# Kernel optimization log

Hardware: AMD Instinct MI355X
Metric: run time of the kernel (lower is better)

## Reference

```python
"""Hybrid interleaved decoder trunk: 4 pre-norm residual layers alternating two token mixers.

Layer i uses token mixer (i mod 2) on its own:
  mixer 0 (layers 0, 2): LFM2-style short gated convolution
      y = W_out( B * conv3( C * X ) ),  [B | C | X] = W_in h   (causal depthwise width-3 conv)
  mixer 1 (layers 1, 3): chunked gMLP spatial gating unit
      [u | v] = W_in h,  v <- LayerNorm(v),  y = W_out( u * (W_s v + b) )
      W_s: per channel group, a 128x128 lower-triangular position-mixing matrix applied inside
      each 128-position chunk (causal within a chunk, no cross-chunk mixing).
Every layer then applies a dense SwiGLU channel mixer and a Gemma-3n style per-layer input
embedding: h += sigmoid(W_g RMSNorm(h)) * (W_p p[i]). A final RMSNorm closes the trunk.

Inputs:  x (BATCH, SEQ, D_MODEL) float32, p (DEPTH, BATCH, SEQ, 256) float32, plus weights.
Output:  (BATCH, SEQ, D_MODEL).
"""
import jax, jax.numpy as jnp
from jax import lax
import numpy as np

D_MODEL = 1024
BATCH = 8
SEQ = 2048
DEPTH = 4

N_MIXERS = 2
N_CONV_LAYERS = (DEPTH + 1) // 2
N_SG_LAYERS = DEPTH // 2
CONV_WIDTH = 3
SG_WIDTH = D_MODEL
SG_GROUPS = 8
SG_GROUP_DIM = SG_WIDTH // SG_GROUPS
CHUNK = 128
D_FF = int(-(-(8 * D_MODEL // 3) // 256) * 256) if (8 * D_MODEL) % 3 == 0 else ((8 * D_MODEL // 3) // 256 + 1) * 256
PLE_DIM = 256
RMS_EPS = 1e-6
LN_EPS = 1e-5


def rms_norm(x, g):
    xf = x.astype(jnp.float32)
    var = jnp.mean(xf * xf, axis=-1, keepdims=True)
    return (xf * lax.rsqrt(var + RMS_EPS)).astype(x.dtype) * g


def layer_norm(x, g, b):
    xf = x.astype(jnp.float32)
    mu = jnp.mean(xf, axis=-1, keepdims=True)
    xc = xf - mu
    var = jnp.mean(xc * xc, axis=-1, keepdims=True)
    return (xc * lax.rsqrt(var + LN_EPS)).astype(x.dtype) * g + b


def causal_depthwise_conv(z, w_conv):
    return lax.conv_general_dilated(
        z, w_conv[:, None, :], window_strides=(1,), padding=[(CONV_WIDTH - 1, 0)],
        dimension_numbers=("NWC", "WIO", "NWC"), feature_group_count=z.shape[-1])


def short_conv_mixer(h, w_in, w_conv, w_out):
    bcx = h @ w_in
    b_gate, c_gate, xx = jnp.split(bcx, 3, axis=-1)
    y = causal_depthwise_conv(c_gate * xx, w_conv)
    return (b_gate * y) @ w_out


def spatial_gating_mixer(h, w_in, v_gain, v_bias, w_s, b_s, w_out):
    bsz, s, _ = h.shape
    u, v = jnp.split(h @ w_in, 2, axis=-1)
    v = layer_norm(v, v_gain, v_bias)
    n_chunks = s // CHUNK
    v = v.reshape(bsz, n_chunks, CHUNK, SG_GROUPS, SG_GROUP_DIM)
    causal = jnp.tril(jnp.ones((CHUNK, CHUNK), dtype=bool))
    w_masked = jnp.where(causal[None], w_s, jnp.zeros_like(w_s))
    mixed = jnp.einsum("gts,bcsgd->bctgd", w_masked, v) + b_s.T[:, :, None]
    y = u * mixed.reshape(bsz, s, SG_WIDTH)
    return y @ w_out


def swiglu_ffn(h, w_gate, w_up, w_down):
    return (jax.nn.silu(h @ w_gate) * (h @ w_up)) @ w_down


def setup_inputs(seed: int = 0) -> dict:
    key = jax.random.key(seed)
    ks = jax.random.split(key, 24)
    f32 = jnp.float32
    D = D_MODEL

    def nrm(k, shape, scale):
        return jax.random.normal(k, shape, f32) * scale

    def gain(k, shape):
        return 1.0 + 0.02 * jax.random.normal(k, shape, f32)

    causal = np.tril(np.ones((CHUNK, CHUNK), dtype=np.float32))
    return {
        "x": nrm(ks[0], (BATCH, SEQ, D), 1.0),
        "p": nrm(ks[1], (DEPTH, BATCH, SEQ, PLE_DIM), 1.0),
        "mix_norm": gain(ks[2], (DEPTH, D)),
        "conv_w_in": nrm(ks[3], (N_CONV_LAYERS, D, 3 * D), D ** -0.5),
        "conv_w": nrm(ks[4], (N_CONV_LAYERS, CONV_WIDTH, D), CONV_WIDTH ** -0.5),
        "conv_w_out": nrm(ks[5], (N_CONV_LAYERS, D, D), D ** -0.5),
        "sg_w_in": nrm(ks[6], (N_SG_LAYERS, D, 2 * SG_WIDTH), D ** -0.5),
        "sg_v_gain": gain(ks[7], (N_SG_LAYERS, SG_WIDTH)),
        "sg_v_bias": nrm(ks[8], (N_SG_LAYERS, SG_WIDTH), 0.02),
        "sg_w_spatial": nrm(ks[9], (N_SG_LAYERS, SG_GROUPS, CHUNK, CHUNK), 0.5 * CHUNK ** -0.5) * causal,
        "sg_b_spatial": gain(ks[10], (N_SG_LAYERS, SG_GROUPS, CHUNK)),
        "sg_w_out": nrm(ks[11], (N_SG_LAYERS, SG_WIDTH, D), SG_WIDTH ** -0.5),
        "ffn_norm": gain(ks[12], (DEPTH, D)),
        "ffn_w_gate": nrm(ks[13], (DEPTH, D, D_FF), D ** -0.5),
        "ffn_w_up": nrm(ks[14], (DEPTH, D, D_FF), D ** -0.5),
        "ffn_w_down": nrm(ks[15], (DEPTH, D_FF, D), D_FF ** -0.5),
        "ple_norm": gain(ks[16], (DEPTH, D)),
        "ple_w_gate": nrm(ks[17], (DEPTH, D, D), D ** -0.5),
        "ple_w_proj": nrm(ks[18], (DEPTH, PLE_DIM, D), 0.5 * PLE_DIM ** -0.5),
        "final_norm": gain(ks[19], (D,)),
    }


def reference(x, p, mix_norm, conv_w_in, conv_w, conv_w_out, sg_w_in, sg_v_gain, sg_v_bias,
              sg_w_spatial, sg_b_spatial, sg_w_out, ffn_norm, ffn_w_gate, ffn_w_up, ffn_w_down,
              ple_norm, ple_w_gate, ple_w_proj, final_norm):
    h = x
    for i in range(DEPTH):
        j = i // N_MIXERS
        hn = rms_norm(h, mix_norm[i])
        if i % N_MIXERS == 0:
            mix = short_conv_mixer(hn, conv_w_in[j], conv_w[j], conv_w_out[j])
        else:
            mix = spatial_gating_mixer(hn, sg_w_in[j], sg_v_gain[j], sg_v_bias[j],
                                       sg_w_spatial[j], sg_b_spatial[j], sg_w_out[j])
        h = h + mix
        h = h + swiglu_ffn(rms_norm(h, ffn_norm[i]), ffn_w_gate[i], ffn_w_up[i], ffn_w_down[i])
        gate = jax.nn.sigmoid(rms_norm(h, ple_norm[i]) @ ple_w_gate[i])
        h = h + gate * (p[i] @ ple_w_proj[i])
    return rms_norm(h, final_norm)
```

## Files before the change

### kernel.hip

```cpp
#include <hip/hip_runtime.h>
#include <hip/hip_cooperative_groups.h>
#include <cstdio>
#include <cstdint>
#include <type_traits>
namespace cg = cooperative_groups;

namespace pg8 {
#define PG8_LAS __attribute__((address_space(3)))
typedef unsigned short bf16_t;
typedef short bf16x8 __attribute__((ext_vector_type(8)));
typedef float f32x4 __attribute__((ext_vector_type(4)));
typedef unsigned u32x4 __attribute__((ext_vector_type(4)));
constexpr int BM = 256, BK = 64, HALF = 128, HTB = HALF * BK * 2  , STAGE_BYTES = 8 * HTB, NXCD = 8, WGM = 8;

__host__ __device__ __forceinline__ int lds_byte(int r, int c) { const int st = (r >> 4) * 2 + (c >> 5), rr = r & 15, cc = c & 31, ob = rr * 64 + cc * 2; return st * 1024 + (ob ^ (((ob >> 9) & 1) << 5)); }
__host__ __device__ __forceinline__ void stage_rc(int b, int& R, int& C) { const int st = b / 1024, sb = b % 1024, swz = sb ^ (((sb >> 9) & 1) << 5); R = (st >> 1) * 16 + swz / 64; C = (st & 1) * 32 + (swz % 64) / 2; }
__host__ __device__ __forceinline__ int perm32(int rho) { const int n = rho >> 4, i = rho & 15; return 8 * (i >> 2) + 4 * n + (i & 3); }

struct Unit { int pm, pn; };
struct Gemm { const bf16_t* A; const bf16_t* Bt; int M, N, K; };

struct StaticOrder {
    int nM, nN, nwg, G, c;
    __host__ __device__ void init(int M, int N, int G_, int c_) { nM = M / BM; nN = N / BM; nwg = nM * nN; G = G_; c = c_; }
    __host__ __device__ bool next(int i, Unit& u) const {
        const long L = (long)i * G + c; if (L >= nwg) return false;
        int wgid = (int)L; { const int q = nwg / NXCD, r = nwg % NXCD, xcd = wgid % NXCD, off = wgid / NXCD; wgid = (xcd < r ? xcd * (q + 1) : r * (q + 1) + (xcd - r) * q) + off; }
        const int nig = WGM * nN, gid = wgid / nig, fm = gid * WGM, gsz = (nM - fm) < WGM ? (nM - fm) : WGM;
        u.pm = fm + ((wgid % nig) % gsz); u.pn = (wgid % nig) / gsz; return true;
    }
    __device__ __forceinline__ void a_ready(const Unit&) const {}
    __device__ __forceinline__ void done(const Unit&) const {}
};

__device__ __forceinline__ unsigned cvt_pk_bf16(float lo, float hi) { unsigned r; asm volatile("v_cvt_pk_bf16_f32 %0, %1, %2" : "=v"(r) : "v"(lo), "v"(hi)); return r; }
typedef float f32x2 __attribute__((ext_vector_type(2)));
typedef unsigned u32x2 __attribute__((ext_vector_type(2)));
enum { MODE_CONV_IN = 0, MODE_SG_IN = 1, MODE_FFN_UP = 2, MODE_RES = 3, MODE_PLE = 4, MODE_PROJ = 5, MODE_NOP = 6 };
__device__ __forceinline__ float bflo(unsigned u) { return __uint_as_float(u << 16); }
__device__ __forceinline__ float bfhi(unsigned u) { return __uint_as_float(u & 0xffff0000u); }
__device__ __forceinline__ float sigm(float z) { return __builtin_amdgcn_rcpf(1.0f + __builtin_amdgcn_exp2f(z * -1.4426950408889634f)); }
constexpr int EPI_P_OFF = 131072 + 4096;
constexpr size_t EW_ST0 = 1u << 20, EW_ST1 = 2u << 20, EW_VST = 3u << 20, EW_HB0 = 142u << 20, EW_HB1 = 174u << 20, EW_PROJ = 206u << 20, EW_R = 238u << 20;
#ifndef EPI_GRP
#define EPI_GRP 2
#endif
#ifndef WT_STORES
#define WT_STORES 1
#endif
__device__ __forceinline__ void st16(bf16_t* base, unsigned elem_off, u32x4 w) {
#if WT_STORES
    __builtin_amdgcn_raw_buffer_store_b128(w, __builtin_amdgcn_make_buffer_rsrc(base, 0, 0x10000000, 0x00020000), elem_off * 2u, 0, 16);
#else
    *(u32x4*)(base + elem_off) = w;
#endif
}
struct Epi {
    static constexpr int GRP = EPI_GRP;
    static constexpr bool PERM = true, AFTER_DRAIN = false;
    int mode, sb;
    unsigned char* ws;
    __device__ __forceinline__ bool uses_rs() const { return mode == MODE_CONV_IN || mode == MODE_SG_IN || mode == MODE_FFN_UP || mode == MODE_PLE; }
    __device__ __forceinline__ void load_sv(const Unit& u, int wr, int fr, f32x4 (&sv)[8]) const {
        const float* stats_in = (const float*)(ws + (sb ? EW_ST1 : EW_ST0)); const int row0 = u.pm * BM + wr * 64 + fr;
#pragma unroll
        for (int i = 0; i < 8; ++i) sv[i] = *(const f32x4*)(stats_in + (size_t)(row0 + (i >> 2) * HALF + (i & 3) * 16) * 4);
    }
    static __device__ __forceinline__ void reduce_sv(const f32x4 (&sv)[8], float (&rsv)[8]) {
#pragma unroll
        for (int i = 0; i < 8; ++i) rsv[i] = __builtin_amdgcn_rsqf(((sv[i][0] + sv[i][1]) + (sv[i][2] + sv[i][3])) * (1.0f / 1024.0f) + 1e-6f);
    }
    __device__ __forceinline__ void operator()(f32x4 (&acc)[2][2][4][2], const Unit& u, const Unit& nxt, bool has_next, float (&rsv)[8], int wr, int wc, int fr, int fq, PG8_LAS unsigned char* lds) const {
        const int row0 = u.pm * BM + wr * 64 + fr;
        const int cl = wc * 32 + 8 * fq;
        const int md = mode;
        bf16_t* o0 = (bf16_t*)(ws + EW_R); bf16_t* o1 = (bf16_t*)(ws + EW_R + (32u << 20));
        if (md == MODE_RES || md == MODE_PLE) {
            const bf16_t* hc = (const bf16_t*)(ws + (sb ? EW_HB1 : EW_HB0)); bf16_t* hn = (bf16_t*)(ws + (sb ? EW_HB0 : EW_HB1)); const bf16_t* proj = (const bf16_t*)(ws + EW_PROJ);
            PG8_LAS float* P = (PG8_LAS float*)(lds + EPI_P_OFF);
            auto run = [&](auto grp_c, auto ple_c) { constexpr int GRPL = decltype(grp_c)::value; constexpr bool ISPLE = decltype(ple_c)::value;
#pragma unroll
            for (int gi = 0; gi < 8; gi += GRPL) {
                u32x4 hv[GRPL][2], pv[GRPL][2];
#pragma unroll
                for (int mm = 0; mm < GRPL; ++mm)
#pragma unroll
                    for (int bj = 0; bj < 2; ++bj) { const int ai = (gi + mm) >> 2, m = (gi + mm) & 3; const size_t off = (size_t)(row0 + ai * HALF + m * 16) * 1024 + u.pn * 256 + bj * HALF + cl;
                        hv[mm][bj] = *(const u32x4*)(hc + off); if (ISPLE) pv[mm][bj] = *(const u32x4*)(proj + off); }
#pragma unroll
                for (int mm = 0; mm < GRPL; ++mm) { const int ai = (gi + mm) >> 2, m = (gi + mm) & 3; const float rs = rsv[gi + mm]; float q = 0.f;
#pragma unroll
                    for (int bj = 0; bj < 2; ++bj) { const size_t off = (size_t)(row0 + ai * HALF + m * 16) * 1024 + u.pn * 256 + bj * HALF + cl;
                        f32x4 d0 = acc[ai][bj][m][0], d1 = acc[ai][bj][m][1];
                        if (ISPLE) { const u32x4 pw = pv[mm][bj];
                            d0 = (f32x4){sigm(d0[0] * rs) * bflo(pw.x), sigm(d0[1] * rs) * bfhi(pw.x), sigm(d0[2] * rs) * bflo(pw.y), sigm(d0[3] * rs) * bfhi(pw.y)};
                            d1 = (f32x4){sigm(d1[0] * rs) * bflo(pw.z), sigm(d1[1] * rs) * bfhi(pw.z), sigm(d1[2] * rs) * bflo(pw.w), sigm(d1[3] * rs) * bfhi(pw.w)}; }
                        const u32x4 hw = hv[mm][bj];
                        const f32x4 h0 = (f32x4){bflo(hw.x), bfhi(hw.x), bflo(hw.y), bfhi(hw.y)} + d0, h1 = (f32x4){bflo(hw.z), bfhi(hw.z), bflo(hw.w), bfhi(hw.w)} + d1;
                        q += ((h0[0] * h0[0] + h0[1] * h0[1]) + (h0[2] * h0[2] + h0[3] * h0[3])) + ((h1[0] * h1[0] + h1[1] * h1[1]) + (h1[2] * h1[2] + h1[3] * h1[3]));
                        u32x4 w; w.x = cvt_pk_bf16(h0[0], h0[1]); w.y = cvt_pk_bf16(h0[2], h0[3]); w.z = cvt_pk_bf16(h1[0], h1[1]); w.w = cvt_pk_bf16(h1[2], h1[3]);
                        st16(hn, (unsigned)off, w); }
                    q += __shfl_xor(q, 16); q += __shfl_xor(q, 32);
                    if (fq == 0) P[(ai * HALF + wr * 64 + m * 16 + fr) * 4 + wc] = q; }
                asm volatile("" ::: "memory");
            }
            };
            if (md == MODE_PLE) run(std::integral_constant<int, 4>{}, std::integral_constant<bool, true>{}); else run(std::integral_constant<int, 4>{}, std::integral_constant<bool, false>{});
            asm volatile("s_waitcnt lgkmcnt(0)" ::: "memory"); __builtin_amdgcn_s_barrier(); asm volatile("" ::: "memory");
            { int t = threadIdx.x; asm volatile("" : "+v"(t));
              if (t < 256) { const f32x4 p = *(const PG8_LAS f32x4*)(P + t * 4); ((float*)(ws + (sb ? EW_ST0 : EW_ST1)))[(size_t)(u.pm * BM + t) * 4 + u.pn] = (p[0] + p[1]) + (p[2] + p[3]); } }
            return;
        }
        f32x4 svn[8]; load_sv(has_next ? nxt : u, wr, fr, svn);
#pragma unroll
        for (int ai = 0; ai < 2; ++ai)
#pragma unroll
            for (int m = 0; m < 4; ++m) {
                const int row = row0 + ai * HALF + m * 16;
                const float rs = rsv[ai * 4 + m];
                if (md == MODE_CONV_IN) {
                    if (u.pn < 8) {
                        const f32x4 v0 = (acc[ai][0][m][0] * rs) * (acc[ai][1][m][0] * rs), v1 = (acc[ai][0][m][1] * rs) * (acc[ai][1][m][1] * rs);
                        u32x4 w; w.x = cvt_pk_bf16(v0[0], v0[1]); w.y = cvt_pk_bf16(v0[2], v0[3]); w.z = cvt_pk_bf16(v1[0], v1[1]); w.w = cvt_pk_bf16(v1[2], v1[3]);
                        st16(o1, (unsigned)(row * 1024 + u.pn * 128 + cl), w);
                    } else {
#pragma unroll
                        for (int bj = 0; bj < 2; ++bj) { const f32x4 v0 = acc[ai][bj][m][0] * rs, v1 = acc[ai][bj][m][1] * rs;
                            u32x4 w; w.x = cvt_pk_bf16(v0[0], v0[1]); w.y = cvt_pk_bf16(v0[2], v0[3]); w.z = cvt_pk_bf16(v1[0], v1[1]); w.w = cvt_pk_bf16(v1[2], v1[3]);
                            st16(o0, (unsigned)(row * 1024 + (u.pn - 8) * 256 + bj * HALF + cl), w); }
                    }
                } else if (md == MODE_SG_IN) {
                    bf16_t* dstb = (u.pn < 4 ? o0 : o1);
                    float s = 0.f, q = 0.f;
#pragma unroll
                    for (int bj = 0; bj < 2; ++bj) { const f32x4 v0 = acc[ai][bj][m][0] * rs, v1 = acc[ai][bj][m][1] * rs;
                        s += ((v0[0] + v0[1]) + (v0[2] + v0[3])) + ((v1[0] + v1[1]) + (v1[2] + v1[3]));
                        q += ((v0[0] * v0[0] + v0[1] * v0[1]) + (v0[2] * v0[2] + v0[3] * v0[3])) + ((v1[0] * v1[0] + v1[1] * v1[1]) + (v1[2] * v1[2] + v1[3] * v1[3]));
                        u32x4 w; w.x = cvt_pk_bf16(v0[0], v0[1]); w.y = cvt_pk_bf16(v0[2], v0[3]); w.z = cvt_pk_bf16(v1[0], v1[1]); w.w = cvt_pk_bf16(v1[2], v1[3]);
                        st16(dstb, (unsigned)(row * 1024 + (u.pn & 3) * 256 + cl + bj * HALF), w); }
                    if (u.pn >= 4) {
                        s += __shfl_xor(s, 16); s += __shfl_xor(s, 32); q += __shfl_xor(q, 16); q += __shfl_xor(q, 32);
                        if (fq == 0) *(f32x2*)((float*)(ws + EW_VST) + ((size_t)row * 16 + (u.pn - 4) * 4 + wc) * 2) = (f32x2){s, q};
                    }
                } else if (md == MODE_FFN_UP) {
                    const f32x2 rs2 = (f32x2){rs, rs}, nl2 = (f32x2){rs * -1.4426950408889634f, rs * -1.4426950408889634f};
                    unsigned wv[4];
#pragma unroll
                    for (int n = 0; n < 2; ++n)
#pragma unroll
                        for (int h = 0; h < 2; ++h) { const f32x2 ga = (f32x2){acc[ai][0][m][n][2 * h], acc[ai][0][m][n][2 * h + 1]}, ua = (f32x2){acc[ai][1][m][n][2 * h], acc[ai][1][m][n][2 * h + 1]};
                            const f32x2 g = ga * rs2, up = ua * rs2, t = ga * nl2;
                            f32x2 e; e.x = __builtin_amdgcn_exp2f(t.x); e.y = __builtin_amdgcn_exp2f(t.y);
                            const f32x2 d = e + 1.0f; f32x2 r; r.x = __builtin_amdgcn_rcpf(d.x); r.y = __builtin_amdgcn_rcpf(d.y);
                            const f32x2 o = (g * r) * up; wv[n * 2 + h] = cvt_pk_bf16(o.x, o.y); }
                    u32x4 w; w.x = wv[0]; w.y = wv[1]; w.z = wv[2]; w.w = wv[3];
                    st16(o0, (unsigned)(row * 2816 + u.pn * 128 + cl), w);
                } else if (md == MODE_NOP) {
                } else {
                    bf16_t* po = (bf16_t*)(ws + EW_PROJ);
#pragma unroll
                    for (int bj = 0; bj < 2; ++bj) { const f32x4 v0 = acc[ai][bj][m][0], v1 = acc[ai][bj][m][1];
                        u32x4 w; w.x = cvt_pk_bf16(v0[0], v0[1]); w.y = cvt_pk_bf16(v0[2], v0[3]); w.z = cvt_pk_bf16(v1[0], v1[1]); w.w = cvt_pk_bf16(v1[2], v1[3]);
                        st16(po, (unsigned)(row * 1024 + u.pn * 256 + bj * HALF + cl), w); }
                }
            }
        reduce_sv(svn, rsv);
    }
};

#ifndef SERP_K
#define SERP_K 1
#endif
template <class Epi, class Sched, bool ALIGN_EPI = false, bool SP2 = false>
__device__ __forceinline__ void gemm_phase(PG8_LAS unsigned char* lds, const Gemm g, const Sched& S, const Epi& E) {
    int tid_ = threadIdx.x; asm volatile("" : "+v"(tid_));
    const int tid = tid_, wid = __builtin_amdgcn_readfirstlane(tid >> 6), lane = tid & 63, wr = wid >> 2, wc = wid & 3, fr = lane & 15, fq = lane >> 4;
    const int K = g.K, nt = K / BK;
    unsigned voffA[2], voffB[2];
#pragma unroll
    for (int i = 0; i < 2; ++i) { int R, C; stage_rc(tid * 16 + i * 8192, R, C); const int Rb = Epi::PERM ? ((R & ~31) + perm32(R & 31)) : R;
        voffA[i] = (unsigned)(R * K + C) * 2u; voffB[i] = (unsigned)(Rb * K + C) * 2u; }
    const size_t kstep = (size_t)(BK * 2);
    const size_t hstep = (size_t)HALF * K * 2;
    const size_t tstep = 2 * hstep;
    const unsigned ldsw = (unsigned)wid * 1024u;
    const int aoff = lds_byte(wr * 64 + fr, fq * 8), boff = lds_byte(wc * 32 + fr, fq * 8);
#define PG8_SA(b, h) (((b) * 2 + (h)) * HTB)
#define PG8_SB(b, h) ((4 + (b) * 2 + (h)) * HTB)
#define PG8_STAGE(bufoff, gbase, voff) do { _Pragma("unroll") for (int _i = 0; _i < 2; ++_i) \
        __builtin_amdgcn_global_load_lds((const unsigned*)((const char*)(gbase) + (voff)[_i]), (PG8_LAS unsigned*)(lds + (bufoff) + ldsw + _i * 8192), 16, 0, 0); } while (0)
#define PG8_LDA(dst, b, h) do { _Pragma("unroll") for (int m = 0; m < 4; ++m) _Pragma("unroll") for (int k = 0; k < 2; ++k) dst[m][k] = *(const PG8_LAS bf16x8*)(lds + PG8_SA(b, h) + aoff + m * 2048 + k * 1024); } while (0)
#define PG8_LDB(dst, b, h) do { _Pragma("unroll") for (int n = 0; n < 2; ++n) _Pragma("unroll") for (int k = 0; k < 2; ++k) dst[n][k] = *(const PG8_LAS bf16x8*)(lds + PG8_SB(b, h) + boff + n * 2048 + k * 1024); } while (0)
#define PG8_MMA(ai, bj, At, Bt) do { __builtin_amdgcn_s_setprio(1); _Pragma("unroll") for (int m = 0; m < 4; ++m) _Pragma("unroll") for (int n = 0; n < 2; ++n) _Pragma("unroll") for (int k = 0; k < 2; ++k) \
// ... 207 lines not shown
    return v;
}
__device__ __forceinline__ void tr_item(const float* W, int ldw, int K, int src_col0, bf16* WT, int dst_row0, int kb, const float* gain, LAS float* scr, int lane) {
    const int k0 = 64 * kb, c4 = (lane & 7) * 4, r8 = lane >> 3;
    f32x4 v[8]; float gg[8];
#pragma unroll
    for (int i = 0; i < 8; ++i) { v[i] = __builtin_nontemporal_load((const f32x4*)(W + (size_t)(k0 + 8 * i + r8) * ldw + src_col0 + c4)); gg[i] = gain ? gain[k0 + 8 * i + r8] : 1.f; }
#pragma unroll
    for (int i = 0; i < 8; ++i) { LAS float* sp = scr + (8 * i + r8) * 33 + c4; sp[0] = v[i][0] * gg[i]; sp[1] = v[i][1] * gg[i]; sp[2] = v[i][2] * gg[i]; sp[3] = v[i][3] * gg[i]; }
    LDS_WAIT(); asm volatile("" ::: "memory");
    const int c = lane & 7;
#pragma unroll
    for (int j = 0; j < 4; ++j) { const int n = (lane >> 3) + 8 * j; const LAS float* s = scr + (8 * c) * 33 + n;
        v4u o; o.x = pk2(s[0 * 33], s[1 * 33]); o.y = pk2(s[2 * 33], s[3 * 33]); o.z = pk2(s[4 * 33], s[5 * 33]); o.w = pk2(s[6 * 33], s[7 * 33]);
        pg8::st16(WT, (unsigned)((dst_row0 + n) * K + k0 + 8 * c), o); }
    LDS_WAIT(); asm volatile("" ::: "memory");
}
struct Args { const float* in[20]; float* out; unsigned char* ws; };

__device__ __forceinline__ void prologue(const Args& a, LAS unsigned char* lds, int vcu, int G, int wave, int lane, int tid) {
    LAS float* scr = (LAS float*)(lds + wave * 16384);
    const int gw = vcu * NWAVES + wave, NGW = G * NWAVES;
    unsigned char* ws = a.ws;
    constexpr int I_GU = 16 * 176, I_DN = 44 * 32, I_PG = 16 * 32, I_PP = 4 * 32, I_CIN = 16 * 96, I_COUT = 16 * 32, I_SIN = 16 * 64, I_SOUT = 16 * 32;
    constexpr int I_COMMON = I_GU + I_DN + I_PG + I_PP, I_CONVL = I_COMMON + I_CIN + I_COUT, I_SGL = I_COMMON + I_SIN + I_SOUT, I_PAIR = I_CONVL + I_SGL;
    for (int it = gw; it < 2 * I_PAIR; it += NGW) {
        const int j = it / I_PAIR; int r = it % I_PAIR; int L = 2 * j; bool conv = true;
        if (r >= I_CONVL) { r -= I_CONVL; L += 1; conv = false; }
        unsigned char* wl = ws + WS_W + (size_t)L * W_LAYER;
        if (r < I_GU) { const int kb = r / 176, nb = r % 176, tile = nb >> 3, w = (nb & 7) * 32;
            const float* src = (w < 128 ? a.in[13] : a.in[14]) + (size_t)L * D * FF;
            tr_item(src, FF, D, tile * 128 + (w & 127), (bf16*)(wl + W_GU), nb * 32, kb, a.in[12] + L * D, scr, lane); continue; } r -= I_GU;
        if (r < I_DN) { const int kb = r / 32, nb = r % 32; tr_item(a.in[15] + (size_t)L * FF * D, D, FF, nb * 32, (bf16*)(wl + W_DN), nb * 32, kb, nullptr, scr, lane); continue; } r -= I_DN;
        if (r < I_PG) { const int kb = r / 32, nb = r % 32; tr_item(a.in[17] + (size_t)L * D * D, D, D, nb * 32, (bf16*)(wl + W_PG), nb * 32, kb, a.in[16] + L * D, scr, lane); continue; } r -= I_PG;
        if (r < I_PP) { const int kb = r / 32, nb = r % 32; tr_item(a.in[18] + (size_t)L * PLE * D, D, PLE, nb * 32, (bf16*)(wl + W_PP), nb * 32, kb, nullptr, scr, lane); continue; } r -= I_PP;
        if (conv) {
            unsigned char* wc_ = ws + WS_W + W_CONV + (size_t)j * W_CONV_STRIDE;
            if (r < I_CIN) { const int kb = r / 96, nb = r % 96, tile = nb >> 3, w = (nb & 7) * 32;
                const int sc = tile < 8 ? ((w < 128 ? 1024 : 2048) + tile * 128 + (w & 127)) : ((tile - 8) * 256 + w);
                tr_item(a.in[3] + (size_t)j * D * 3 * D, 3 * D, D, sc, (bf16*)(wc_ + W_CIN), nb * 32, kb, a.in[2] + L * D, scr, lane); continue; } r -= I_CIN;
            { const int kb = r / 32, nb = r % 32; tr_item(a.in[5] + (size_t)j * D * D, D, D, nb * 32, (bf16*)(wc_ + W_COUT), nb * 32, kb, nullptr, scr, lane); }
        } else {
            unsigned char* wsg = ws + WS_W + W_SG + (size_t)j * W_SG_STRIDE;
            if (r < I_SIN) { const int kb = r / 64, nb = r % 64; tr_item(a.in[6] + (size_t)j * D * 2 * D, 2 * D, D, nb * 32, (bf16*)(wsg + W_SIN), nb * 32, kb, a.in[2] + L * D, scr, lane); continue; } r -= I_SIN;
            { const int kb = r / 32, nb = r % 32; tr_item(a.in[11] + (size_t)j * D * D, D, D, nb * 32, (bf16*)(wsg + W_SOUT), nb * 32, kb, nullptr, scr, lane); }
        }
    }
    const int gt = vcu * NWAVES * 64 + tid, GT = G * NWAVES * 64;
    for (int i = gt; i < 2 * NGRP * CHUNK * CHUNK / 8; i += GT) {
        const int j = i / (NGRP * CHUNK * CHUNK / 8), e = (i % (NGRP * CHUNK * CHUNK / 8)) * 8, t = (e >> 7) & 127, s0 = e & 127;
        const f32x4* sp = (const f32x4*)(a.in[9] + (size_t)j * NGRP * CHUNK * CHUNK + e); f32x4 x0 = sp[0], x1 = sp[1];
        float v[8] = {x0[0], x0[1], x0[2], x0[3], x1[0], x1[1], x1[2], x1[3]};
#pragma unroll
        for (int k = 0; k < 8; ++k) if (s0 + k > t) v[k] = 0.f;
        v4u o; o.x = pk2(v[0], v[1]); o.y = pk2(v[2], v[3]); o.z = pk2(v[4], v[5]); o.w = pk2(v[6], v[7]);
        pg8::st16((bf16*)(ws + WS_W + W_SG + (size_t)j * W_SG_STRIDE + W_SS), (unsigned)e, o);
    }
    for (int i = gt; i < DEPTH * M * PLE / 8; i += 4 * GT) {
        f32x4 x0[4], x1[4];
#pragma unroll
        for (int k = 0; k < 4; ++k) { const f32x4* sp = (const f32x4*)(a.in[1] + (size_t)(i + k * GT) * 8); x0[k] = __builtin_nontemporal_load(sp); x1[k] = __builtin_nontemporal_load(sp + 1); }
#pragma unroll
        for (int k = 0; k < 4; ++k) { v4u o; o.x = pk2(x0[k][0], x0[k][1]); o.y = pk2(x0[k][2], x0[k][3]); o.z = pk2(x1[k][0], x1[k][1]); o.w = pk2(x1[k][2], x1[k][3]);
            pg8::st16((bf16*)(ws + WS_PB), (unsigned)(i + k * GT) * 8u, o); }
    }
    for (int m = gw; m < M; m += 2 * NGW) {
        f32x4 v[2][4]; float s[2];
#pragma unroll
        for (int r = 0; r < 2; ++r) { const f32x4* xr = (const f32x4*)(a.in[0] + (size_t)(m + r * NGW) * D) + lane;
#pragma unroll
            for (int k = 0; k < 4; ++k) v[r][k] = __builtin_nontemporal_load(xr + 64 * k); }
#pragma unroll
        for (int r = 0; r < 2; ++r) { s[r] = 0.f;
#pragma unroll
            for (int k = 0; k < 4; ++k) s[r] += (v[r][k][0] * v[r][k][0] + v[r][k][1] * v[r][k][1]) + (v[r][k][2] * v[r][k][2] + v[r][k][3] * v[r][k][3]);
            s[r] = wave_sum(s[r]);
            v2u* o8 = (v2u*)((bf16*)(ws + WS_HB0) + (size_t)(m + r * NGW) * D) + lane;
#pragma unroll
            for (int k = 0; k < 4; ++k) { v2u o; o.x = pk2(v[r][k][0], v[r][k][1]); o.y = pk2(v[r][k][2], v[r][k][3]); o8[64 * k] = o; }
            if (lane < 4) ((float*)(ws + WS_ST0))[(size_t)(m + r * NGW) * 4 + lane] = lane == 0 ? s[r] : 0.f; }
    }
}

__device__ __forceinline__ void conv_mid(const bf16* CX, const bf16* BG, bf16* OUT, const float* cw, int gt, int GT) {
    for (int item = gt; item < (M / 16) * 128; item += GT) {
        const int c0 = (item & 127) * 8, t0 = (item >> 7) * 16;
        float w0[8], w1[8], w2[8], p2[8], p1[8];
        { const f32x4* wp = (const f32x4*)(cw + c0); const f32x4 a0 = wp[0], a1 = wp[1], b0 = wp[256], b1 = wp[257], d0 = wp[512], d1 = wp[513];
#pragma unroll
          for (int k = 0; k < 4; ++k) { w0[k] = a0[k]; w0[4 + k] = a1[k]; w1[k] = b0[k]; w1[4 + k] = b1[k]; w2[k] = d0[k]; w2[4 + k] = d1[k]; } }
        if ((t0 & (SEQ - 1)) == 0) {
#pragma unroll
            for (int k = 0; k < 8; ++k) { p2[k] = 0.f; p1[k] = 0.f; }
        } else {
            const v4u a = *(const v4u*)(CX + (size_t)(t0 - 2) * D + c0), b = *(const v4u*)(CX + (size_t)(t0 - 1) * D + c0);
            p2[0] = blo(a.x); p2[1] = bhi(a.x); p2[2] = blo(a.y); p2[3] = bhi(a.y); p2[4] = blo(a.z); p2[5] = bhi(a.z); p2[6] = blo(a.w); p2[7] = bhi(a.w);
            p1[0] = blo(b.x); p1[1] = bhi(b.x); p1[2] = blo(b.y); p1[3] = bhi(b.y); p1[4] = blo(b.z); p1[5] = bhi(b.z); p1[6] = blo(b.w); p1[7] = bhi(b.w);
        }
#pragma unroll 16
        for (int r = 0; r < 16; ++r) {
            const size_t off = (size_t)(t0 + r) * D + c0;
            const v4u cu = *(const v4u*)(CX + off), bu = *(const v4u*)(BG + off);
            float c[8] = {blo(cu.x), bhi(cu.x), blo(cu.y), bhi(cu.y), blo(cu.z), bhi(cu.z), blo(cu.w), bhi(cu.w)};
            float b[8] = {blo(bu.x), bhi(bu.x), blo(bu.y), bhi(bu.y), blo(bu.z), bhi(bu.z), blo(bu.w), bhi(bu.w)};
            float o[8];
#pragma unroll
            for (int k = 0; k < 8; ++k) { o[k] = b[k] * (w0[k] * p2[k] + w1[k] * p1[k] + w2[k] * c[k]); p2[k] = p1[k]; p1[k] = c[k]; }
            v4u w; w.x = pk2(o[0], o[1]); w.y = pk2(o[2], o[3]); w.z = pk2(o[4], o[5]); w.w = pk2(o[6], o[7]);
            pg8::st16(OUT, (unsigned)off, w);
        }
    }
}

constexpr int VT_STRIDE = 272;
__device__ __forceinline__ void spatial_mid(const bf16* V, const bf16* U, bf16* OUT, const float* vst, const bf16* Wsb, const float* vgain, const float* vbias, const float* bsp,
                                            LAS unsigned char* lds, int vcu, int G, int wave, int lane, int tid) {
    LAS f32x2* mr = (LAS f32x2*)lds;
    LAS unsigned char* vT = lds + 1024;
    const int fr = lane & 15, fq = lane >> 4;
    for (int it = vcu; it < (M / CHUNK) * NGRP; it += G) {
        const int g = it & 7, c = it >> 3; const size_t rbase = (size_t)c * CHUNK;
        const int t0 = 16 * wave, nks = (wave >> 1) + 1;
        f32x4 sp8[8];
        if (tid < 128) { const f32x4* sp = (const f32x4*)(vst + (rbase + tid) * 32);
#pragma unroll
            for (int k = 0; k < 8; ++k) sp8[k] = sp[k]; }
        const int dc = (tid & 15) * 8;
        v4u vu[4];
#pragma unroll
        for (int k = 0; k < 4; ++k) vu[k] = *(const v4u*)(V + (rbase + ((tid + 512 * k) >> 4)) * D + g * 128 + dc);
        const f32x4* gp = (const f32x4*)(vgain + g * 128 + dc); const f32x4* bp = (const f32x4*)(vbias + g * 128 + dc);
        const f32x4 g0 = gp[0], g1 = gp[1], b0 = bp[0], b1 = bp[1];
        const bf16* wrow = Wsb + ((size_t)(g * 128 + t0 + fr)) * 128 + 8 * fq;
        bf16x8 wf[4];
#pragma unroll
        for (int ks = 0; ks < 4; ++ks) wf[ks] = *(const bf16x8*)(wrow + 32 * (ks < nks ? ks : 0));
        const float bs = bsp[g * 128 + t0 + fr];
        const bf16* urow = U + (rbase + t0 + fr) * D + g * 128 + 4 * fq; bf16* orow = OUT + (rbase + t0 + fr) * D + g * 128 + 4 * fq;
        v2u uu[8];
#pragma unroll
        for (int db = 0; db < 8; ++db) uu[db] = *(const v2u*)(urow + 16 * db);
        if (tid < 128) { float s = 0.f, q = 0.f;
#pragma unroll
            for (int k = 0; k < 8; ++k) { s += sp8[k][0] + sp8[k][2]; q += sp8[k][1] + sp8[k][3]; }
            const float mean = s * (1.0f / 1024.0f), var = fmaxf(q * (1.0f / 1024.0f) - mean * mean, 0.f);
            mr[tid] = (f32x2){mean, __builtin_amdgcn_rsqf(var + 1e-5f)};
        }
        __syncthreads();
        const float gg[8] = {g0[0], g0[1], g0[2], g0[3], g1[0], g1[1], g1[2], g1[3]}, bb[8] = {b0[0], b0[1], b0[2], b0[3], b1[0], b1[1], b1[2], b1[3]};
#pragma unroll
        for (int k = 0; k < 4; ++k) {
            const int s = (tid + 512 * k) >> 4;
            const f32x2 st = mr[s];
            const float x[8] = {blo(vu[k].x), bhi(vu[k].x), blo(vu[k].y), bhi(vu[k].y), blo(vu[k].z), bhi(vu[k].z), blo(vu[k].w), bhi(vu[k].w)};
#pragma unroll
            for (int i = 0; i < 8; ++i) { const float y = (x[i] - st.x) * st.y * gg[i] + bb[i]; const unsigned pk = pk2(y, 0.f);
                *(LAS unsigned short*)(vT + (dc + i) * VT_STRIDE + s * 2) = (unsigned short)pk; }
        }
        __syncthreads();
        pg8::f32x4 acc[8];
#pragma unroll
        for (int db = 0; db < 8; ++db) acc[db] = (pg8::f32x4){0.f, 0.f, 0.f, 0.f};
#pragma unroll
        for (int ks = 0; ks < 4; ++ks) {
            if (ks < nks) {
#pragma unroll
                for (int db = 0; db < 8; ++db) {
                    const bf16x8 vf = *(const LAS bf16x8*)(vT + (16 * db + fr) * VT_STRIDE + (32 * ks + 8 * fq) * 2);
                    acc[db] = __builtin_amdgcn_mfma_f32_16x16x32_bf16(vf, wf[ks], acc[db], 0, 0, 0);
                }
            }
        }
#pragma unroll
        for (int db = 0; db < 8; ++db) {
            v2u o; o.x = pk2(blo(uu[db].x) * (acc[db][0] + bs), bhi(uu[db].x) * (acc[db][1] + bs)); o.y = pk2(blo(uu[db].y) * (acc[db][2] + bs), bhi(uu[db].y) * (acc[db][3] + bs));
            *(v2u*)(orow + 16 * db) = o;
        }
        __syncthreads();
    }
}

__device__ __forceinline__ void final_norm(float* out, const bf16* h, const float* stats, const float* gain, int gw, int NGW, int lane) {
    f32x4 gv[4];
#pragma unroll
    for (int k = 0; k < 4; ++k) gv[k] = ((const f32x4*)gain)[lane + 64 * k];
    for (int m = gw; m < M; m += NGW) {
        const f32x4 a = *(const f32x4*)(stats + (size_t)m * 4);
        const float rs = __builtin_amdgcn_rsqf(((a[0] + a[1]) + (a[2] + a[3])) * (1.0f / 1024.0f) + 1e-6f);
        const v2u* hr = (const v2u*)(h + (size_t)m * D) + lane; f32x4* xr = (f32x4*)(out + (size_t)m * D) + lane;
        v2u hv[4];
#pragma unroll
        for (int k = 0; k < 4; ++k) hv[k] = hr[64 * k];
#pragma unroll
        for (int k = 0; k < 4; ++k) { const f32x4 v = (f32x4){blo(hv[k].x), bhi(hv[k].x), blo(hv[k].y), bhi(hv[k].y)}; xr[64 * k] = v * rs * gv[k]; }
    }
}
#ifndef STAGGER
#define STAGGER 0
#endif
#ifndef REP_G2
#define REP_G2 1
#endif
#ifndef REP_DN
#define REP_DN 1
#endif
#ifndef REP_PL
#define REP_PL 1
#endif
#ifndef REP_MID
#define REP_MID 1
#endif
#ifndef REP_PRO
#define REP_PRO 1
#endif
#ifndef REP_G1
#define REP_G1 1
#endif
#ifndef REP_UP
#define REP_UP 1
#endif
#ifndef REP_PJ
#define REP_PJ 1
#endif
__global__ void __launch_bounds__(NWAVES * 64, 2) trunk_fwd(Args args) {
    extern __shared__ __attribute__((aligned(16))) unsigned char lds_raw[];
    LAS unsigned char* lds = (LAS unsigned char*)lds_raw;
    const int tid = threadIdx.x, lane = tid & 63, wave = __builtin_amdgcn_readfirstlane(tid >> 6);
    const int G = gridDim.x; int vcu; { const int bx = blockIdx.x; vcu = (G % 8 == 0) ? (bx % 8) * (G / 8) + bx / 8 : bx; }
    unsigned char* ws = args.ws;
    for (int u = tid; u < (LDS_BYTES - LDSCTL_OFF) / 4; u += NWAVES * 64) ((LAS unsigned*)(lds + LDSCTL_OFF))[u] = 0u;
    __syncthreads();
    volatile LAS unsigned* MISC = (volatile LAS unsigned*)(lds + MISC_OFF);
    XcdBarrier bar = xcd_barrier_post((unsigned*)(ws + WS_CTL) + XCD_BAR_WORDS_OFF, MISC + 8);

    for (int rp = 0; rp < REP_PRO; ++rp) prologue(args, lds, vcu, G, wave, lane, tid);
    if (args.ws == nullptr) cg::this_grid().sync();
    xcd_barrier(bar);

    int sb = 0;
    for (int L = 0; L < DEPTH; ++L) {
        const int j = L >> 1; const bool conv = (L & 1) == 0;
        unsigned char* wl = ws + WS_W + (size_t)L * W_LAYER;
        unsigned char* wm = conv ? ws + WS_W + W_CONV + (size_t)j * W_CONV_STRIDE : ws + WS_W + W_SG + (size_t)j * W_SG_STRIDE;
        for (int s = 0; s < 7; ++s) {
            if (s == 1) {
                int tid = threadIdx.x; asm volatile("" : "+v"(tid)); const int lane = tid & 63;
                for (int rp = 0; rp < REP_MID; ++rp) {
                    bf16* mo = (bf16*)(ws + (rp + 1 < REP_MID ? WS_PROJ : WS_R));
                    if (conv) conv_mid((const bf16*)(ws + WS_R + 32 * MiB), (const bf16*)(ws + WS_R), mo, args.in[4] + (size_t)j * 3 * D, vcu * NWAVES * 64 + tid, G * NWAVES * 64);
                    else spatial_mid((const bf16*)(ws + WS_R + 32 * MiB), (const bf16*)(ws + WS_R), mo, (const float*)(ws + WS_VST), (const bf16*)(wm + W_SS),
                                     args.in[7] + (size_t)j * D, args.in[8] + (size_t)j * D, args.in[10] + (size_t)j * NGRP * CHUNK, lds, vcu, G, wave, lane, tid);
                }
            } else {
                const int rem_up = (M / 256) * (2 * FF / 256) % G;
                const int ls = (STAGGER && rem_up != 0 && (int)blockIdx.x >= rem_up && (s == 3 || s == 4)) ? 7 - s : s;
                pg8::Gemm g; pg8::Epi E;
                E.sb = sb; E.ws = ws;
                g.M = M; g.K = D; g.N = D; g.A = (const bf16*)(ws + (sb ? WS_HB1 : WS_HB0)); g.Bt = nullptr; E.mode = pg8::MODE_RES;
                bool upd = false;
                if (ls == 0) { g.Bt = (const bf16*)(wm + (conv ? W_CIN : W_SIN)); g.N = conv ? 3 * D : 2 * D; E.mode = conv ? pg8::MODE_CONV_IN : pg8::MODE_SG_IN; }
                else if (ls == 2) { g.A = (const bf16*)(ws + WS_R); g.Bt = (const bf16*)(wm + (conv ? W_COUT : W_SOUT)); E.mode = pg8::MODE_RES; upd = true; }
                else if (ls == 3) { g.Bt = (const bf16*)(wl + W_GU); g.N = 2 * FF; E.mode = pg8::MODE_FFN_UP; }
                else if (ls == 4) { g.A = (const bf16*)(ws + WS_PB) + (size_t)L * M * PLE; g.Bt = (const bf16*)(wl + W_PP); g.K = PLE; E.mode = pg8::MODE_PROJ; }
                else if (ls == 5) { g.A = (const bf16*)(ws + WS_R); g.Bt = (const bf16*)(wl + W_DN); g.K = FF; E.mode = pg8::MODE_RES; upd = true; }
                else { g.Bt = (const bf16*)(wl + W_PG); E.mode = pg8::MODE_PLE; upd = true; }
                pg8::StaticOrder S; S.init(M, g.N, G, (int)blockIdx.x);
                if (ls == 4) { const int rem = (M / 256) * (2 * FF / 256) % G;
                    if (rem != 0) { if ((int)blockIdx.x >= rem) S.init(M, g.N, G - rem, (int)blockIdx.x - rem); else S.nwg = 0; } }
                const int nrep = (ls == 0) ? REP_G1 : (ls == 3) ? REP_UP : (ls == 4) ? REP_PJ : (ls == 2) ? REP_G2 : (ls == 5) ? REP_DN : (ls == 6) ? REP_PL : 1;
                const int real_mode = E.mode;
                for (int rp = 0; rp < nrep; ++rp) { E.mode = (rp + 1 < nrep && (real_mode == pg8::MODE_RES || real_mode == pg8::MODE_PLE)) ? pg8::MODE_NOP : real_mode; pg8::gemm_phase<pg8::Epi, pg8::StaticOrder, true, true>(lds, g, S, E); }
                if (upd) sb ^= 1;
            }
            if (s != 3) xcd_barrier(bar);
        }
    }
    final_norm(args.out, (const bf16*)(ws + (sb ? WS_HB1 : WS_HB0)), (const float*)(ws + (sb ? WS_ST1 : WS_ST0)), args.in[19], vcu * NWAVES + wave, G * NWAVES, lane);
}

extern "C" void kernel_launch(void* const* d_in, const int* in_sizes, int n_in, void* d_out, int out_size, void* d_ws, size_t ws_size, hipStream_t stream) {
    static int grid = 0;
    if (grid == 0) {
        if (n_in != 20 || in_sizes[0] != M * D || out_size != M * D || ws_size < WS_END) { fprintf(stderr, "kernel_launch: unexpected shapes (n_in %d, in0 %d, out %d, ws %zu)\n", n_in, n_in > 0 ? in_sizes[0] : -1, out_size, ws_size); grid = -1; return; }
        int dev = 0, cus = 0, per_cu = 0;
        if (hipGetDevice(&dev) != hipSuccess || hipDeviceGetAttribute(&cus, hipDeviceAttributeMultiprocessorCount, dev) != hipSuccess) { grid = -1; return; }
        if (hipFuncSetAttribute((const void*)trunk_fwd, hipFuncAttributeMaxDynamicSharedMemorySize, LDS_BYTES) != hipSuccess) { fprintf(stderr, "kernel_launch: hipFuncSetAttribute failed\n"); grid = -1; return; }
        if (hipOccupancyMaxActiveBlocksPerMultiprocessor(&per_cu, (const void*)trunk_fwd, NWAVES * 64, LDS_BYTES) != hipSuccess || per_cu < 1) { fprintf(stderr, "kernel_launch: occupancy query says %d\n", per_cu); (void)hipGetLastError(); grid = -1; return; }
        grid = cus * (per_cu < 1 ? 1 : 1);
    }
    if (grid < 0) return;
    if (hipMemsetAsync((char*)d_ws + WS_CTL, 0, CTL_ZERO_BYTES, stream) != hipSuccess) return;
    Args a{};
    for (int i = 0; i < 20; ++i) a.in[i] = (const float*)d_in[i];
    a.out = (float*)d_out; a.ws = (unsigned char*)d_ws;
    void* kargs[] = {&a};
    hipError_t e = hipLaunchCooperativeKernel((const void*)trunk_fwd, dim3(grid), dim3(NWAVES * 64), kargs, LDS_BYTES, stream);
    if (e != hipSuccess) fprintf(stderr, "kernel_launch: cooperative launch failed: %s (grid %d)\n", hipGetErrorString(e), grid);
}
```

Measured before the change: 1.904 ms.

## Fuse short-conv mixing into the B-gate GEMM epilogue, drop separate conv pass

For conv layers, the input projection GEMM now produces only the C and X columns (product written to workspace). A second GEMM stage computes the B gate columns, and its epilogue applies the causal width-3 depthwise conv by reading the current row and the two previous rows of C*X, then multiplies by B. This replaces the standalone conv_mid pass. It removes one full read and write of B and the elementwise pass, but adds shifted reads of neighbouring rows in the epilogue. The PLE epilogue group size also drops from 4 to 2, and final_norm now takes its wave and lane indices from threadIdx.

```diff
diff --git a/kernel.hip b/kernel.hip
--- a/kernel.hip
+++ b/kernel.hip
@@ -36,7 +36,7 @@
 __device__ __forceinline__ unsigned cvt_pk_bf16(float lo, float hi) { unsigned r; asm volatile("v_cvt_pk_bf16_f32 %0, %1, %2" : "=v"(r) : "v"(lo), "v"(hi)); return r; }
 typedef float f32x2 __attribute__((ext_vector_type(2)));
 typedef unsigned u32x2 __attribute__((ext_vector_type(2)));
-enum { MODE_CONV_IN = 0, MODE_SG_IN = 1, MODE_FFN_UP = 2, MODE_RES = 3, MODE_PLE = 4, MODE_PROJ = 5, MODE_NOP = 6 };
+enum { MODE_CONV_IN = 0, MODE_SG_IN = 1, MODE_FFN_UP = 2, MODE_RES = 3, MODE_PLE = 4, MODE_PROJ = 5, MODE_NOP = 6, MODE_CONV_B = 7 };
 __device__ __forceinline__ float bflo(unsigned u) { return __uint_as_float(u << 16); }
 __device__ __forceinline__ float bfhi(unsigned u) { return __uint_as_float(u & 0xffff0000u); }
 __device__ __forceinline__ float sigm(float z) { return __builtin_amdgcn_rcpf(1.0f + __builtin_amdgcn_exp2f(z * -1.4426950408889634f)); }
@@ -59,8 +59,8 @@
     static constexpr int GRP = EPI_GRP;
     static constexpr bool PERM = true, AFTER_DRAIN = false;
     int mode, sb;
-    unsigned char* ws;
-    __device__ __forceinline__ bool uses_rs() const { return mode == MODE_CONV_IN || mode == MODE_SG_IN || mode == MODE_FFN_UP || mode == MODE_PLE; }
+    unsigned char* ws; const float* aux;
+    __device__ __forceinline__ bool uses_rs() const { return mode == MODE_CONV_IN || mode == MODE_SG_IN || mode == MODE_FFN_UP || mode == MODE_PLE || mode == MODE_CONV_B; }
     __device__ __forceinline__ void load_sv(const Unit& u, int wr, int fr, f32x4 (&sv)[8]) const {
         const float* stats_in = (const float*)(ws + (sb ? EW_ST1 : EW_ST0)); const int row0 = u.pm * BM + wr * 64 + fr;
 #pragma unroll
@@ -105,10 +105,44 @@
                 asm volatile("" ::: "memory");
             }
             };
-            if (md == MODE_PLE) run(std::integral_constant<int, 4>{}, std::integral_constant<bool, true>{}); else run(std::integral_constant<int, 4>{}, std::integral_constant<bool, false>{});
+            if (md == MODE_PLE) run(std::integral_constant<int, 2>{}, std::integral_constant<bool, true>{}); else run(std::integral_constant<int, 4>{}, std::integral_constant<bool, false>{});
             asm volatile("s_waitcnt lgkmcnt(0)" ::: "memory"); __builtin_amdgcn_s_barrier(); asm volatile("" ::: "memory");
             { int t = threadIdx.x; asm volatile("" : "+v"(t));
               if (t < 256) { const f32x4 p = *(const PG8_LAS f32x4*)(P + t * 4); ((float*)(ws + (sb ? EW_ST0 : EW_ST1)))[(size_t)(u.pm * BM + t) * 4 + u.pn] = (p[0] + p[1]) + (p[2] + p[3]); } }
+            return;
+        }
+        if (md == MODE_CONV_B) {
+            const __amdgpu_buffer_rsrc_t cxr = __builtin_amdgcn_make_buffer_rsrc(ws + EW_R + (32u << 20), 0, 32 << 20, 0x00020000);
+#pragma unroll
+            for (int bj = 0; bj < 2; ++bj) {
+                u32x4 res[8];
+                int col = u.pn * 256 + bj * HALF + cl; asm volatile("" : "+v"(col));
+                float w0[8], w1[8], w2[8];
+                { const f32x4* wp = (const f32x4*)(aux + col); const f32x4 a0 = wp[0], a1 = wp[1], b0 = wp[256], b1 = wp[257], d0 = wp[512], d1 = wp[513];
+#pragma unroll
+                  for (int k = 0; k < 4; ++k) { w0[k] = a0[k]; w0[4 + k] = a1[k]; w1[k] = b0[k]; w1[4 + k] = b1[k]; w2[k] = d0[k]; w2[4 + k] = d1[k]; } }
+#pragma unroll
+                for (int gi = 0; gi < 8; gi += 2) {
+                    u32x4 c0[2], c1[2], c2[2];
+#pragma unroll
+                    for (int mm = 0; mm < 2; ++mm) { const int row = row0 + ((gi + mm) >> 2) * HALF + ((gi + mm) & 3) * 16;
+                        const unsigned off = (unsigned)(row * 1024 + col) * 2u;
+                        c0[mm] = __builtin_amdgcn_raw_buffer_load_b128(cxr, off, 0, 0); c1[mm] = __builtin_amdgcn_raw_buffer_load_b128(cxr, off - 2048u, 0, 0); c2[mm] = __builtin_amdgcn_raw_buffer_load_b128(cxr, off - 4096u, 0, 0); }
+#pragma unroll
+                    for (int mm = 0; mm < 2; ++mm) { const int ai = (gi + mm) >> 2, m = (gi + mm) & 3; const int row = row0 + ai * HALF + m * 16, pos = row & 2047; const float rs = rsv[gi + mm];
+                        const float k1 = pos >= 1 ? 1.f : 0.f, k2 = pos >= 2 ? 1.f : 0.f;
+                        const float x0[8] = {bflo(c0[mm].x), bfhi(c0[mm].x), bflo(c0[mm].y), bfhi(c0[mm].y), bflo(c0[mm].z), bfhi(c0[mm].z), bflo(c0[mm].w), bfhi(c0[mm].w)};
+                        const float x1[8] = {bflo(c1[mm].x), bfhi(c1[mm].x), bflo(c1[mm].y), bfhi(c1[mm].y), bflo(c1[mm].z), bfhi(c1[mm].z), bflo(c1[mm].w), bfhi(c1[mm].w)};
+                        const float x2[8] = {bflo(c2[mm].x), bfhi(c2[mm].x), bflo(c2[mm].y), bfhi(c2[mm].y), bflo(c2[mm].z), bfhi(c2[mm].z), bflo(c2[mm].w), bfhi(c2[mm].w)};
+                        float o[8];
+#pragma unroll
+                        for (int k = 0; k < 8; ++k) { const float b = acc[ai][bj][m][k >> 2][k & 3] * rs; o[k] = b * (w0[k] * (x2[k] * k2) + w1[k] * (x1[k] * k1) + w2[k] * x0[k]); }
+                        u32x4 w; w.x = cvt_pk_bf16(o[0], o[1]); w.y = cvt_pk_bf16(o[2], o[3]); w.z = cvt_pk_bf16(o[4], o[5]); w.w = cvt_pk_bf16(o[6], o[7]); res[gi + mm] = w; }
+                    asm volatile("" ::: "memory");
+                }
+#pragma unroll
+                for (int i = 0; i < 8; ++i) st16(o0, (unsigned)((row0 + (i >> 2) * HALF + (i & 3) * 16) * 1024 + u.pn * 256 + bj * HALF + cl), res[i]);
+            }
             return;
         }
         f32x4 svn[8]; load_sv(has_next ? nxt : u, wr, fr, svn);
@@ -482,36 +516,6 @@
     }
 }
 
-__device__ __forceinline__ void conv_mid(const bf16* CX, const bf16* BG, bf16* OUT, const float* cw, int gt, int GT) {
-    for (int item = gt; item < (M / 16) * 128; item += GT) {
-        const int c0 = (item & 127) * 8, t0 = (item >> 7) * 16;
-        float w0[8], w1[8], w2[8], p2[8], p1[8];
-        { const f32x4* wp = (const f32x4*)(cw + c0); const f32x4 a0 = wp[0], a1 = wp[1], b0 = wp[256], b1 = wp[257], d0 = wp[512], d1 = wp[513];
-#pragma unroll
-          for (int k = 0; k < 4; ++k) { w0[k] = a0[k]; w0[4 + k] = a1[k]; w1[k] = b0[k]; w1[4 + k] = b1[k]; w2[k] = d0[k]; w2[4 + k] = d1[k]; } }
-        if ((t0 & (SEQ - 1)) == 0) {
-#pragma unroll
-            for (int k = 0; k < 8; ++k) { p2[k] = 0.f; p1[k] = 0.f; }
-        } else {
-            const v4u a = *(const v4u*)(CX + (size_t)(t0 - 2) * D + c0), b = *(const v4u*)(CX + (size_t)(t0 - 1) * D + c0);
-            p2[0] = blo(a.x); p2[1] = bhi(a.x); p2[2] = blo(a.y); p2[3] = bhi(a.y); p2[4] = blo(a.z); p2[5] = bhi(a.z); p2[6] = blo(a.w); p2[7] = bhi(a.w);
-            p1[0] = blo(b.x); p1[1] = bhi(b.x); p1[2] = blo(b.y); p1[3] = bhi(b.y); p1[4] = blo(b.z); p1[5] = bhi(b.z); p1[6] = blo(b.w); p1[7] = bhi(b.w);
-        }
-#pragma unroll 16
-        for (int r = 0; r < 16; ++r) {
-            const size_t off = (size_t)(t0 + r) * D + c0;
-            const v4u cu = *(const v4u*)(CX + off), bu = *(const v4u*)(BG + off);
-            float c[8] = {blo(cu.x), bhi(cu.x), blo(cu.y), bhi(cu.y), blo(cu.z), bhi(cu.z), blo(cu.w), bhi(cu.w)};
-            float b[8] = {blo(bu.x), bhi(bu.x), blo(bu.y), bhi(bu.y), blo(bu.z), bhi(bu.z), blo(bu.w), bhi(bu.w)};
-            float o[8];
-#pragma unroll
-            for (int k = 0; k < 8; ++k) { o[k] = b[k] * (w0[k] * p2[k] + w1[k] * p1[k] + w2[k] * c[k]); p2[k] = p1[k]; p1[k] = c[k]; }
-            v4u w; w.x = pk2(o[0], o[1]); w.y = pk2(o[2], o[3]); w.z = pk2(o[4], o[5]); w.w = pk2(o[6], o[7]);
-            pg8::st16(OUT, (unsigned)off, w);
-        }
-    }
-}
-
 constexpr int VT_STRIDE = 272;
 __device__ __forceinline__ void spatial_mid(const bf16* V, const bf16* U, bf16* OUT, const float* vst, const bf16* Wsb, const float* vgain, const float* vbias, const float* bsp,
                                             LAS unsigned char* lds, int vcu, int G, int wave, int lane, int tid) {
@@ -643,22 +647,22 @@
         unsigned char* wl = ws + WS_W + (size_t)L * W_LAYER;
         unsigned char* wm = conv ? ws + WS_W + W_CONV + (size_t)j * W_CONV_STRIDE : ws + WS_W + W_SG + (size_t)j * W_SG_STRIDE;
         for (int s = 0; s < 7; ++s) {
-            if (s == 1) {
+            if (s == 1 && !conv) {
                 int tid = threadIdx.x; asm volatile("" : "+v"(tid)); const int lane = tid & 63;
                 for (int rp = 0; rp < REP_MID; ++rp) {
                     bf16* mo = (bf16*)(ws + (rp + 1 < REP_MID ? WS_PROJ : WS_R));
-                    if (conv) conv_mid((const bf16*)(ws + WS_R + 32 * MiB), (const bf16*)(ws + WS_R), mo, args.in[4] + (size_t)j * 3 * D, vcu * NWAVES * 64 + tid, G * NWAVES * 64);
-                    else spatial_mid((const bf16*)(ws + WS_R + 32 * MiB), (const bf16*)(ws + WS_R), mo, (const float*)(ws + WS_VST), (const bf16*)(wm + W_SS),
+                    spatial_mid((const bf16*)(ws + WS_R + 32 * MiB), (const bf16*)(ws + WS_R), mo, (const float*)(ws + WS_VST), (const bf16*)(wm + W_SS),
                                      args.in[7] + (size_t)j * D, args.in[8] + (size_t)j * D, args.in[10] + (size_t)j * NGRP * CHUNK, lds, vcu, G, wave, lane, tid);
                 }
             } else {
                 const int rem_up = (M / 256) * (2 * FF / 256) % G;
                 const int ls = (STAGGER && rem_up != 0 && (int)blockIdx.x >= rem_up && (s == 3 || s == 4)) ? 7 - s : s;
                 pg8::Gemm g; pg8::Epi E;
-                E.sb = sb; E.ws = ws;
+                E.sb = sb; E.ws = ws; E.aux = nullptr;
                 g.M = M; g.K = D; g.N = D; g.A = (const bf16*)(ws + (sb ? WS_HB1 : WS_HB0)); g.Bt = nullptr; E.mode = pg8::MODE_RES;
                 bool upd = false;
-                if (ls == 0) { g.Bt = (const bf16*)(wm + (conv ? W_CIN : W_SIN)); g.N = conv ? 3 * D : 2 * D; E.mode = conv ? pg8::MODE_CONV_IN : pg8::MODE_SG_IN; }
+                if (ls == 0) { g.Bt = (const bf16*)(wm + (conv ? W_CIN : W_SIN)); g.N = 2 * D; E.mode = conv ? pg8::MODE_CONV_IN : pg8::MODE_SG_IN; }
+                else if (ls == 1) { g.Bt = (const bf16*)(wm + W_CIN) + (size_t)2 * D * D; E.mode = pg8::MODE_CONV_B; E.aux = args.in[4] + (size_t)j * 3 * D; }
                 else if (ls == 2) { g.A = (const bf16*)(ws + WS_R); g.Bt = (const bf16*)(wm + (conv ? W_COUT : W_SOUT)); E.mode = pg8::MODE_RES; upd = true; }
                 else if (ls == 3) { g.Bt = (const bf16*)(wl + W_GU); g.N = 2 * FF; E.mode = pg8::MODE_FFN_UP; }
                 else if (ls == 4) { g.A = (const bf16*)(ws + WS_PB) + (size_t)L * M * PLE; g.Bt = (const bf16*)(wl + W_PP); g.K = PLE; E.mode = pg8::MODE_PROJ; }
@@ -675,7 +679,8 @@
             if (s != 3) xcd_barrier(bar);
         }
     }
-    final_norm(args.out, (const bf16*)(ws + (sb ? WS_HB1 : WS_HB0)), (const float*)(ws + (sb ? WS_ST1 : WS_ST0)), args.in[19], vcu * NWAVES + wave, G * NWAVES, lane);
+    int tf = threadIdx.x; asm volatile("" : "+v"(tf));
+    final_norm(args.out, (const bf16*)(ws + (sb ? WS_HB1 : WS_HB0)), (const float*)(ws + (sb ? WS_ST1 : WS_ST0)), args.in[19], vcu * NWAVES + (tf >> 6), G * NWAVES, tf & 63);
 }
 
 extern "C" void kernel_launch(void* const* d_in, const int* in_sizes, int n_in, void* d_out, int out_size, void* d_ws, size_t ws_size, hipStream_t stream) {
```

Measured after the change: 1.893 ms (median of 3 runs). Within noise of the previous version (-0.6%).
